# Performance work log

Measured on AMD Instinct MI355X. Metric: run time of the kernel, lower is better.

The kernel has to match this reference:

```python
import math
import jax
import jax.numpy as jnp
from jax import lax


D_MODEL = 1024
BATCH = 8
SEQ = 4096
DEPTH = 2

GRID_W = 64
CTX_LEN = 256
HEAD_DIM = 64
ATTN_W = D_MODEL // 2
N_Q_HEADS = ATTN_W // HEAD_DIM
N_KV_HEADS = max(1, N_Q_HEADS // 4)
GQA_GROUP = N_Q_HEADS // N_KV_HEADS
KV_W = N_KV_HEADS * HEAD_DIM
ROPE_AXIS_DIM = HEAD_DIM // 2
ROPE_THETA = 10000.0
Q_BLOCK = 128
FOURIER_W = D_MODEL // 4
FOURIER_GROUPS = 4
FOURIER_GROUP_DIM = FOURIER_W // FOURIER_GROUPS
HYENA_W = D_MODEL - ATTN_W - FOURIER_W
HYENA_BANDS = 16
HYENA_EMB = 1 + 2 * HYENA_BANDS
HYENA_FILTER_W = 64
HYENA_FAST_DECAY = 0.3
HYENA_SLOW_DECAY = 1.5
HYENA_TARGET = 1e-2
MIX_W = ATTN_W + FOURIER_W + HYENA_W
Q0 = 0
K0 = ATTN_W
V0 = K0 + KV_W
F0 = V0 + KV_W
H0 = F0 + FOURIER_W
IN_W = H0 + 3 * HYENA_W
D_FF = int(math.ceil(8 * D_MODEL / 3 / 128)) * 128
NORM_EPS = 1e-6


def rmsnorm(x, g):
    xf = x.astype(jnp.float32)
    y = xf * lax.rsqrt(jnp.mean(xf * xf, axis=-1, keepdims=True) + NORM_EPS)
    return (y * g.astype(jnp.float32)).astype(x.dtype)


def dwconv3(u, w, b):
    up = jnp.pad(u, ((0, 0), (1, 1), (0, 0)))
    return up[:, :-2] * w[0] + up[:, 1:-1] * w[1] + up[:, 2:] * w[2] + b


def rope2d(x, ang_r, ang_c):
    def rot(xa, ang):
        cos = jnp.cos(ang)[:, None, :].astype(xa.dtype)
        sin = jnp.sin(ang)[:, None, :].astype(xa.dtype)
        x1, x2 = jnp.split(xa, 2, axis=-1)
        return jnp.concatenate([x1 * cos - x2 * sin, x2 * cos + x1 * sin], axis=-1)
    xr, xc = jnp.split(x, 2, axis=-1)
    return jnp.concatenate([rot(xr, ang_r), rot(xc, ang_c)], axis=-1)


def attend(q, k, v):
    s = jnp.einsum('bqhgd,bkhd->bhgqk', q, k).astype(jnp.float32) * (HEAD_DIM ** -0.5)
    p = jax.nn.softmax(s, axis=-1).astype(v.dtype)
    return jnp.einsum('bhgqk,bkhd->bqhgd', p, v)


def blocked_attention(q, k, v):
    B, L = q.shape[0], q.shape[1]
    nb = L // Q_BLOCK
    qb = q.reshape(B, nb, Q_BLOCK, N_KV_HEADS, GQA_GROUP, HEAD_DIM).swapaxes(0, 1)
    ob = lax.map(lambda qq: attend(qq, k, v), qb)
    return ob.swapaxes(0, 1).reshape(B, L, ATTN_W)


def fourier_mix(f, w):
    B, L, _ = f.shape
    fg = f.astype(jnp.float32).reshape(B, L, FOURIER_GROUPS, FOURIER_GROUP_DIM)
    y = jnp.fft.fft2(fg, axes=(1, 3), norm='ortho').real.astype(f.dtype)
    return y.reshape(B, L, FOURIER_W) @ w


def hyena_filter(L, w1, b1, fr1, w2, b2, fr2, w3):
    f32 = jnp.float32
    t = jnp.linspace(0.0, 1.0, L, dtype=f32)[:, None]
    bands = jnp.linspace(1e-4, HYENA_BANDS - 1, HYENA_BANDS, dtype=f32)
    ang = (2.0 * math.pi) * jnp.arange(L, dtype=f32)[:, None] / L * bands[None, :]
    z = jnp.concatenate([t, jnp.cos(ang), -jnp.sin(ang)], axis=-1)
    h = jnp.sin(fr1.astype(f32) * (z @ w1.astype(f32) + b1.astype(f32)))
    h = jnp.sin(fr2.astype(f32) * (h @ w2.astype(f32) + b2.astype(f32)))
    h = h @ w3.astype(f32)
    deltas = jnp.abs(jnp.linspace(math.log(HYENA_TARGET) / HYENA_SLOW_DECAY,
                                  math.log(HYENA_TARGET) / HYENA_FAST_DECAY, HYENA_W, dtype=f32))
    decay = jnp.exp(-t * deltas[None, :])
    h_fwd = h[:, :HYENA_W] * decay
    h_bwd = h[:, HYENA_W:] * decay
    two = jnp.concatenate([h_fwd, jnp.zeros((1, HYENA_W), f32), h_bwd[:0:-1]], axis=0)
    return two / jnp.sum(jnp.abs(two), axis=0, keepdims=True)


def hyena_longconv(u, filt, bias):
    L = u.shape[1]
    n = 2 * L
    uf = jnp.fft.rfft(u.astype(jnp.float32), n=n, axis=1)
    kf = jnp.fft.rfft(filt, n=n, axis=0)
    y = jnp.fft.irfft(uf * kf[None], n=n, axis=1)[:, :L]
    return (y + u.astype(jnp.float32) * bias.astype(jnp.float32)).astype(u.dtype)


def hyena_mix(p, conv_w, conv_b, filt, bias):
    uc = dwconv3(p, conv_w, conv_b)
    x0, x1, v = jnp.split(uc, 3, axis=-1)
    return x0 * hyena_longconv(x1 * v, filt, bias)


def conv_ffn(h, w_up, w_c, b_c, w_down):
    u = dwconv3(h @ w_up, w_c, b_c)
    gate, val = jnp.split(u, 2, axis=-1)
    return (jax.nn.silu(gate) * val) @ w_down


def setup_inputs(seed: int = 0) -> dict:
    key = jax.random.key(seed)
    ks = jax.random.split(key, 32)
    f32 = jnp.float32

    def nrm(k, shape, scale):
        return jax.random.normal(k, shape, f32) * scale

    def gain(k, shape):
        return 1.0 + 0.05 * jax.random.normal(k, shape, f32)

    return {
        'x': nrm(ks[0], (BATCH, SEQ, D_MODEL), 1.0),
        'c': nrm(ks[1], (BATCH, D_MODEL), 1.0),
        'ctx': nrm(ks[2], (BATCH, CTX_LEN, D_MODEL), 1.0),
        'c_ctx': nrm(ks[3], (D_MODEL,), 1.0),
        'w_mod': nrm(ks[4], (DEPTH, D_MODEL, 6 * D_MODEL), 0.5 * D_MODEL ** -0.5),
        'b_mod': nrm(ks[5], (DEPTH, 6 * D_MODEL), 0.02),
        'g_pre_mix': gain(ks[6], (DEPTH, D_MODEL)),
        'g_post_mix': gain(ks[7], (DEPTH, D_MODEL)),
        'g_pre_ffn': gain(ks[8], (DEPTH, D_MODEL)),
        'g_post_ffn': gain(ks[9], (DEPTH, D_MODEL)),
        'w_in': nrm(ks[10], (DEPTH, D_MODEL, IN_W), D_MODEL ** -0.5),
        'g_q': gain(ks[11], (DEPTH, HEAD_DIM)),
        'g_k': gain(ks[12], (DEPTH, HEAD_DIM)),
        'w_fourier': nrm(ks[13], (DEPTH, FOURIER_W, FOURIER_W), FOURIER_W ** -0.5),
        'w_hy_conv': nrm(ks[14], (DEPTH, 3, 3 * HYENA_W), 3 ** -0.5),
        'b_hy_conv': nrm(ks[15], (DEPTH, 3 * HYENA_W), 0.02),
        'hy_w1': nrm(ks[16], (DEPTH, HYENA_EMB, HYENA_FILTER_W), HYENA_EMB ** -0.5),
        'hy_b1': nrm(ks[17], (DEPTH, HYENA_FILTER_W), 0.1),
        'hy_fr1': gain(ks[18], (DEPTH, HYENA_FILTER_W)),
        'hy_w2': nrm(ks[19], (DEPTH, HYENA_FILTER_W, HYENA_FILTER_W), HYENA_FILTER_W ** -0.5),
        'hy_b2': nrm(ks[20], (DEPTH, HYENA_FILTER_W), 0.1),
        'hy_fr2': gain(ks[21], (DEPTH, HYENA_FILTER_W)),
        'hy_w3': nrm(ks[22], (DEPTH, HYENA_FILTER_W, 2 * HYENA_W), HYENA_FILTER_W ** -0.5),
        'hy_bias': nrm(ks[23], (DEPTH, HYENA_W), 0.1),
        'w_out': nrm(ks[24], (DEPTH, MIX_W, D_MODEL), MIX_W ** -0.5),
        'w_up': nrm(ks[25], (DEPTH, D_MODEL, 2 * D_FF), D_MODEL ** -0.5),
        'w_ffn_conv': nrm(ks[26], (DEPTH, 3, 2 * D_FF), 3 ** -0.5),
        'b_ffn_conv': nrm(ks[27], (DEPTH, 2 * D_FF), 0.02),
        'w_down': nrm(ks[28], (DEPTH, D_FF, D_MODEL), D_FF ** -0.5),
    }


def reference(x, c, ctx, c_ctx, w_mod, b_mod, g_pre_mix, g_post_mix, g_pre_ffn, g_post_ffn,
              w_in, g_q, g_k, w_fourier, w_hy_conv, b_hy_conv, hy_w1, hy_b1, hy_fr1,
              hy_w2, hy_b2, hy_fr2, hy_w3, hy_bias, w_out, w_up, w_ffn_conv, b_ffn_conv, w_down):
    B, L, _ = x.shape
    C = ctx.shape[1]
    ROWS = L // GRID_W
    row = jnp.repeat(jnp.arange(ROWS, dtype=jnp.float32), GRID_W)
    col = jnp.tile(jnp.arange(GRID_W, dtype=jnp.float32), ROWS)
    inv = ROPE_THETA ** (-jnp.arange(0, ROPE_AXIS_DIM, 2, dtype=jnp.float32) / ROPE_AXIS_DIM)
    ang_r = row[:, None] * inv[None, :]
    ang_c = col[:, None] * inv[None, :]

    for i in range(DEPTH):
        last = i == DEPTH - 1
        mod_x = (jax.nn.silu(c) @ w_mod[i] + b_mod[i])[:, None, :]
        mod_c = (jax.nn.silu(c_ctx) @ w_mod[i] + b_mod[i])[None, None, :]
        sh1, sc1, ga1, sh2, sc2, ga2 = jnp.split(mod_x, 6, axis=-1)
        csh1, csc1, cga1, csh2, csc2, cga2 = jnp.split(mod_c, 6, axis=-1)
        hy_params = (hy_w1[i], hy_b1[i], hy_fr1[i], hy_w2[i], hy_b2[i], hy_fr2[i], hy_w3[i])

        hx = rmsnorm(x, g_pre_mix[i]) * (1.0 + sc1) + sh1
        hc = rmsnorm(ctx, g_pre_mix[i]) * (1.0 + csc1) + csh1
        px = hx @ w_in[i]
        pc = hc @ (w_in[i][:, K0:F0] if last else w_in[i])
        pc_kv = pc if last else pc[..., K0:F0]

        kc = rmsnorm(pc_kv[..., :KV_W].reshape(B, C, N_KV_HEADS, HEAD_DIM), g_k[i])
        vc = pc_kv[..., KV_W:].reshape(B, C, N_KV_HEADS, HEAD_DIM)
        q = rope2d(rmsnorm(px[..., Q0:K0].reshape(B, L, N_Q_HEADS, HEAD_DIM), g_q[i]), ang_r, ang_c)
        k = rope2d(rmsnorm(px[..., K0:V0].reshape(B, L, N_KV_HEADS, HEAD_DIM), g_k[i]), ang_r, ang_c)
        v = px[..., V0:F0].reshape(B, L, N_KV_HEADS, HEAD_DIM)
        k_all = jnp.concatenate([kc, k], axis=1)
        v_all = jnp.concatenate([vc, v], axis=1)
        attn_x = blocked_attention(q.reshape(B, L, N_KV_HEADS, GQA_GROUP, HEAD_DIM), k_all, v_all)
        four_x = fourier_mix(px[..., F0:H0], w_fourier[i])
        hy_x = hyena_mix(px[..., H0:], w_hy_conv[i], b_hy_conv[i], hyena_filter(L, *hy_params), hy_bias[i])
        mix_x = jnp.concatenate([attn_x, four_x, hy_x], axis=-1) @ w_out[i]
        x = x + ga1 * rmsnorm(mix_x, g_post_mix[i])

        if not last:
            qc = rmsnorm(pc[..., Q0:K0].reshape(B, C, N_Q_HEADS, HEAD_DIM), g_q[i])
            attn_c = attend(qc.reshape(B, C, N_KV_HEADS, GQA_GROUP, HEAD_DIM), kc, vc).reshape(B, C, ATTN_W)
            four_c = fourier_mix(pc[..., F0:H0], w_fourier[i])
            hy_c = hyena_mix(pc[..., H0:], w_hy_conv[i], b_hy_conv[i], hyena_filter(C, *hy_params), hy_bias[i])
            mix_c = jnp.concatenate([attn_c, four_c, hy_c], axis=-1) @ w_out[i]
            ctx = ctx + cga1 * rmsnorm(mix_c, g_post_mix[i])

        fx = rmsnorm(x, g_pre_ffn[i]) * (1.0 + sc2) + sh2
        yx = conv_ffn(fx, w_up[i], w_ffn_conv[i], b_ffn_conv[i], w_down[i])
        x = x + ga2 * rmsnorm(yx, g_post_ffn[i])
        if not last:
            fc = rmsnorm(ctx, g_pre_ffn[i]) * (1.0 + csc2) + csh2
            yc = conv_ffn(fc, w_up[i], w_ffn_conv[i], b_ffn_conv[i], w_down[i])
            ctx = ctx + cga2 * rmsnorm(yc, g_post_ffn[i])

    return x
```

## Files before the change

### kernel.hip

```cpp
#define MK_REP 0
#include <hip/hip_runtime.h>
#include <hip/hip_cooperative_groups.h>
#include <hip/hip_bf16.h>
#include <cstdio>
#include <cstdint>
#include <cmath>
namespace cg = cooperative_groups;
__device__ __forceinline__ int mk_tid() { int t = threadIdx.x; asm volatile("" : "+v"(t)); return t; }
namespace pg8 {
#define PG8_LAS __attribute__((address_space(3)))
typedef unsigned short bf16_t;
typedef short bf16x8 __attribute__((ext_vector_type(8)));
typedef float f32x4 __attribute__((ext_vector_type(4)));
typedef unsigned u32x4 __attribute__((ext_vector_type(4)));
constexpr int BM = 256, BK = 64, HALF = 128, HTB = HALF * BK * 2  , STAGE_BYTES = 8 * HTB, NXCD = 8, WGM = 8;

__host__ __device__ __forceinline__ int lds_byte(int r, int c) { const int st = (r >> 4) * 2 + (c >> 5), rr = r & 15, cc = c & 31, ob = rr * 64 + cc * 2; return st * 1024 + (ob ^ (((ob >> 9) & 1) << 5)); }
__host__ __device__ __forceinline__ void stage_rc(int b, int& R, int& C) { const int st = b / 1024, sb = b % 1024, swz = sb ^ (((sb >> 9) & 1) << 5); R = (st >> 1) * 16 + swz / 64; C = (st & 1) * 32 + (swz % 64) / 2; }
__host__ __device__ __forceinline__ int perm32(int rho) { const int n = rho >> 4, i = rho & 15; return 8 * (i >> 2) + 4 * n + (i & 3); }

struct Unit { int pm, pn; };
struct Gemm { const bf16_t* A; const bf16_t* Bt; int M, N, K; };

struct StaticOrder {
// ... 729 lines not shown
        }
#pragma unroll
        for (int e = 0; e < RR; ++e) d[PADI(base + e * stride)] = v[e];
    }
    __syncthreads();
}
template <int LOGN> __device__ __forceinline__ void fft_fwd(LAS f32x2* d, const LAS f32x2* tw, int tid) {
    if constexpr (LOGN == 13) { fft_pass<13, 4, false>(d, tw, 0, tid); fft_pass<13, 4, false>(d, tw, 4, tid); fft_pass<13, 4, false>(d, tw, 8, tid); fft_pass<13, 1, false>(d, tw, 12, tid); }
    else { fft_pass<9, 4, false>(d, tw, 0, tid); fft_pass<9, 4, false>(d, tw, 4, tid); fft_pass<9, 1, false>(d, tw, 8, tid); }
}
template <int LOGN> __device__ __forceinline__ void fft_inv(LAS f32x2* d, const LAS f32x2* tw, int tid) {
    if constexpr (LOGN == 13) { fft_pass<13, 1, true>(d, tw, 12, tid); fft_pass<13, 4, true>(d, tw, 8, tid); fft_pass<13, 4, true>(d, tw, 4, tid); fft_pass<13, 4, true>(d, tw, 0, tid); }
    else { fft_pass<9, 1, true>(d, tw, 8, tid); fft_pass<9, 4, true>(d, tw, 4, tid); fft_pass<9, 4, true>(d, tw, 0, tid); }
}
template <int LOGN> __device__ __forceinline__ void load_tw(LAS f32x2* tw, const f32x2* g, int tid) {
    for (int i = tid; i < (1 << (LOGN - 1)); i += 512) tw[i] = g[i];
}

template <int LOGN> __device__ __forceinline__ void kf_job(LAS unsigned char* lds, const float* hrawT, const f32x2* twg, f32x2* kf, int ch, int tid) {
    constexpr int N = 1 << LOGN, T = N / 2;
    LAS f32x2* d = (LAS f32x2*)lds; LAS f32x2* tw = (LAS f32x2*)(lds + FFT_TW_OFF); LAS float* red = (LAS float*)(lds + FFT_RED_OFF);
    load_tw<LOGN>(tw, twg, tid);
    float s = 0.f;
    for (int n = tid; n < N; n += 512) {
        float v;
        if (n < T) v = hrawT[(size_t)ch * T + n]; else if (n == T) v = 0.f; else v = hrawT[(size_t)(256 + ch) * T + (N - n)];
        d[PADI(n)] = (f32x2){v, 0.f}; s += fabsf(v);
    }
    s = wave_sum(s);
    if ((tid & 63) == 0) red[tid >> 6] = s;
    __syncthreads();
    float tot = 0.f;
#pragma unroll
    for (int i = 0; i < 8; ++i) tot += red[i];
    const float inv = 1.0f / tot;
    for (int n = tid; n < N; n += 512) { f32x2 v = d[PADI(n)]; v.x *= inv; d[PADI(n)] = v; }
    __syncthreads();
    fft_fwd<LOGN>(d, tw, tid);
    for (int n = tid; n < N; n += 512) kf[(size_t)ch * N + n] = d[PADI(n)];
    __syncthreads();
}

template <int LOGN> __device__ __forceinline__ void hyena_job(LAS unsigned char* lds, const bf16_t* PTall, const f32x2* twg, const f32x2* kf, const float* wc, const float* bc, const float* hbias,
                                                            bf16_t* MIXp, int rowbase, int bp, int ch, int tid) {
    constexpr int N = 1 << LOGN, T = N / 2, PER = (T + 511) / 512;
    LAS f32x2* d = (LAS f32x2*)lds; LAS f32x2* tw = (LAS f32x2*)(lds + FFT_TW_OFF);
    load_tw<LOGN>(tw, twg, tid);
    const float w10 = wc[256 + ch], w11 = wc[768 + 256 + ch], w12 = wc[1536 + 256 + ch], b1 = bc[256 + ch];
    const float w20 = wc[512 + ch], w21 = wc[768 + 512 + ch], w22 = wc[1536 + 512 + ch], b2 = bc[512 + ch];
    const float w00 = wc[ch], w01 = wc[768 + ch], w02 = wc[1536 + ch], b0 = bc[ch];
    const float hb = hbias[ch];
    f32x2 ukeep[PER];
#pragma unroll
    for (int i = 0; i < PER; ++i) {
        const int t = tid + 512 * i;
        f32x2 u = (f32x2){0.f, 0.f};
        if (t < T) {
#pragma unroll
            for (int bb = 0; bb < 2; ++bb) {
                const bf16_t* p1 = PTall + ((size_t)(2 * bp + bb) * 768 + 256 + ch) * T; const bf16_t* p2 = PTall + ((size_t)(2 * bp + bb) * 768 + 512 + ch) * T;
                const float a_m = t > 0 ? bf2f(p1[t - 1]) : 0.f, a_0 = bf2f(p1[t]), a_p = t < T - 1 ? bf2f(p1[t + 1]) : 0.f;
                const float c_m = t > 0 ? bf2f(p2[t - 1]) : 0.f, c_0 = bf2f(p2[t]), c_p = t < T - 1 ? bf2f(p2[t + 1]) : 0.f;
                const float x1 = a_m * w10 + a_0 * w11 + a_p * w12 + b1, vv = c_m * w20 + c_0 * w21 + c_p * w22 + b2;
                if (bb == 0) u.x = x1 * vv; else u.y = x1 * vv;
            }
            d[PADI(t)] = u; d[PADI(t + T)] = (f32x2){0.f, 0.f};
        }
        ukeep[i] = u;
    }
    __syncthreads();
    fft_fwd<LOGN>(d, tw, tid);
    for (int n = tid; n < N; n += 512) { const f32x2 a = d[PADI(n)], k = kf[(size_t)ch * N + n]; d[PADI(n)] = (f32x2){a.x * k.x - a.y * k.y, a.x * k.y + a.y * k.x}; }
    __syncthreads();
    fft_inv<LOGN>(d, tw, tid);
    const float sc = 1.0f / (float)N;
#pragma unroll
    for (int i = 0; i < PER; ++i) {
        const int t = tid + 512 * i;
        if (t < T) {
            const f32x2 y = d[PADI(t)] * sc; const f32x2 u = ukeep[i];
#pragma unroll
            for (int bb = 0; bb < 2; ++bb) {
                const bf16_t* p0 = PTall + ((size_t)(2 * bp + bb) * 768 + ch) * T;
                const float a_m = t > 0 ? bf2f(p0[t - 1]) : 0.f, a_0 = bf2f(p0[t]), a_p = t < T - 1 ? bf2f(p0[t + 1]) : 0.f;
                const float x0 = a_m * w00 + a_0 * w01 + a_p * w02 + b0;
                const float yy = bb == 0 ? y.x : y.y, uu = bb == 0 ? u.x : u.y;
                MIXp[(size_t)(rowbase + (2 * bp + bb) * T + t) * MIXK + 1024 + ch] = (bf16_t)f2bf(x0 * (yy + uu * hb));
            }
        }
    }
    __syncthreads();
}

__device__ __forceinline__ void norm_rows(int gw, int NGW, int lane, int nrows, const float* xl_in, const float* xc_in, float* xl_out, float* xc_out,
                                          const bf16_t* Y, const float* gpost, const float* modA, int ga_off,
                                          bf16_t* XN, const float* gpre, const float* modB, int sc_off, int sh_off) {
    for (int row = gw; row < nrows; row += NGW) {
        const bool isctx = row >= ML; const int mb = isctx ? 8 : (row >> 12);
        const float* xin = isctx ? xc_in + (size_t)(row - ML) * DM : xl_in + (size_t)row * DM;
        f32x4 v[4];
#pragma unroll
        for (int j = 0; j < 4; ++j) v[j] = *(const f32x4*)(xin + 4 * lane + 256 * j);
        if (Y) {
            f32x4 y[4]; float s = 0.f;
#pragma unroll
            for (int j = 0; j < 4; ++j) { const u32x2 w = *(const u32x2*)(Y + (size_t)row * DM + 4 * lane + 256 * j); y[j] = (f32x4){bflo(w.x), bfhi(w.x), bflo(w.y), bfhi(w.y)};
                s += (y[j].x * y[j].x + y[j].y * y[j].y) + (y[j].z * y[j].z + y[j].w * y[j].w); }
            const float rstd = rsqrtf(wave_sum(s) * (1.0f / DM) + EPS);
            float* xo = isctx ? xc_out + (size_t)(row - ML) * DM : xl_out + (size_t)row * DM;
#pragma unroll
            for (int j = 0; j < 4; ++j) { const f32x4 g = *(const f32x4*)(gpost + 4 * lane + 256 * j); const f32x4 ga = *(const f32x4*)(modA + (size_t)mb * 6144 + ga_off + 4 * lane + 256 * j);
                v[j] = v[j] + ga * (y[j] * rstd * g); *(f32x4*)(xo + 4 * lane + 256 * j) = v[j]; }
        }
        if (XN) {
            float s = 0.f;
#pragma unroll
            for (int j = 0; j < 4; ++j) s += (v[j].x * v[j].x + v[j].y * v[j].y) + (v[j].z * v[j].z + v[j].w * v[j].w);
            const float rstd = rsqrtf(wave_sum(s) * (1.0f / DM) + EPS);
#pragma unroll
            for (int j = 0; j < 4; ++j) { const f32x4 g = *(const f32x4*)(gpre + 4 * lane + 256 * j); const f32x4 sc = *(const f32x4*)(modB + (size_t)mb * 6144 + sc_off + 4 * lane + 256 * j);
                const f32x4 sh = *(const f32x4*)(modB + (size_t)mb * 6144 + sh_off + 4 * lane + 256 * j);
                const f32x4 o = (v[j] * rstd * g) * (1.0f + sc) + sh; u32x2 w; w.x = pk2(o.x, o.y); w.y = pk2(o.z, o.w);
                *(u32x2*)(XN + (size_t)row * DM + 4 * lane + 256 * j) = w; }
        }
    }
}

__device__ __forceinline__ void glu_pass(int blk, int nblk, int tid, int r0, int nrows, const bf16_t* U, bf16_t* G, const float* wc, const float* bc) {
    const int nitems = nrows / 8;
    for (int it = blk; it < nitems; it += nblk) {
        for (int p = tid; p < 8 * 352; p += 512) {
            const int rl = it * 8 + p / 352, vc = p % 352, j0 = vc * 8; const int r = r0 + rl;
            int t, len; if (r >= ML) { t = (r - ML) & (CL - 1); len = CL; } else { t = r & (SL - 1); len = SL; }
            const bool hm = t > 0, hp = t < len - 1;
            const bf16_t* ur = U + (size_t)rl * UPW + j0;
            const u32x4 z4 = (u32x4){0u, 0u, 0u, 0u};
            const u32x4 g0 = *(const u32x4*)ur, gm = hm ? *(const u32x4*)(ur - UPW) : z4, gp = hp ? *(const u32x4*)(ur + UPW) : z4;
            const u32x4 v0 = *(const u32x4*)(ur + DFF), vm = hm ? *(const u32x4*)(ur + DFF - UPW) : z4, vp = hp ? *(const u32x4*)(ur + DFF + UPW) : z4;
            unsigned outw[4];
#pragma unroll
            for (int q = 0; q < 4; ++q) {
                float res[2];
#pragma unroll
                for (int h = 0; h < 2; ++h) {
                    const int j = j0 + 2 * q + h;
                    const float a_m = h ? bfhi(gm[q]) : bflo(gm[q]), a_0 = h ? bfhi(g0[q]) : bflo(g0[q]), a_p = h ? bfhi(gp[q]) : bflo(gp[q]);
                    const float c_m = h ? bfhi(vm[q]) : bflo(vm[q]), c_0 = h ? bfhi(v0[q]) : bflo(v0[q]), c_p = h ? bfhi(vp[q]) : bflo(vp[q]);
                    const float cg = a_m * wc[j] + a_0 * wc[UPW + j] + a_p * wc[2 * UPW + j] + bc[j];
                    const float cv = c_m * wc[DFF + j] + c_0 * wc[UPW + DFF + j] + c_p * wc[2 * UPW + DFF + j] + bc[DFF + j];
                    const float sg = cg / (1.0f + __expf(-cg));
                    res[h] = sg * cv;
                }
                outw[q] = pk2(res[0], res[1]);
            }
            *(u32x4*)(G + (size_t)rl * DFF + j0) = (u32x4){outw[0], outw[1], outw[2], outw[3]};
        }
    }
}

__device__ __forceinline__ void transpose_item(const float* W, int ldw, bf16_t* WT, int ldt, int nblk, int item, LAS float* scr, int lane, bool remap = false) {
    const int kb = item / nblk, nb = item % nblk, k0 = 64 * kb, n0 = 32 * nb;
    int n0d = n0;
    if (remap) { if (n0 < DFF) n0d = 256 * (n0 >> 7) + (n0 & 127); else { const int c = n0 - DFF; n0d = 256 * (c >> 7) + 128 + (c & 127); } }
#pragma unroll 8
    for (int i = 0; i < 32; ++i) { const int kk = 2 * i + (lane >> 5); scr[kk * 33 + (lane & 31)] = W[(size_t)(k0 + kk) * ldw + n0 + (lane & 31)]; }
    asm volatile("s_waitcnt lgkmcnt(0)" ::: "memory");
    const int c = lane & 7;
#pragma unroll
    for (int j = 0; j < 4; ++j) { const int n = (lane >> 3) + 8 * j; const LAS float* s = scr + (8 * c) * 33 + n;
        u32x4 o; o.x = pk2(s[0 * 33], s[1 * 33]); o.y = pk2(s[2 * 33], s[3 * 33]); o.z = pk2(s[4 * 33], s[5 * 33]); o.w = pk2(s[6 * 33], s[7 * 33]);
        *(u32x4*)(WT + (size_t)(n0d + n) * ldt + k0 + 8 * c) = o; }
    asm volatile("s_waitcnt lgkmcnt(0)" ::: "memory");
}
}

using namespace mk;
typedef const __attribute__((address_space(4))) Params* KP;
__device__ __forceinline__ KP kp_get() { KP p = (KP)__builtin_amdgcn_kernarg_segment_ptr(); asm volatile("" : "+s"(p)); return p; }
#ifndef MK_REP
#define MK_REP 0
#endif
#define REP(k) for (int rep_ = 0; rep_ < 1 + ((MK_REP >> (k)) & 1); ++rep_)
#ifndef MK_EN
#define MK_EN 0xffff
#endif
#define EN(k) if constexpr ((MK_EN >> (k)) & 1)
constexpr int LDS_BYTES = 159744;
constexpr int XCH_OFF = 131072;
// ... 67 lines not shown
    }
    __syncthreads();
}

__device__ __forceinline__ bf16_t* wlayer(unsigned char* ws, int l, size_t off) { return (bf16_t*)(ws + WS_W + (size_t)l * W_LAYER + off); }
constexpr size_t OFF_WIN = 0, OFF_WOUT = 4 * MiB, OFF_WUP = 7 * MiB, OFF_WDOWN = 18 * MiB;

__device__ __forceinline__ void setup0(KP pp, LAS unsigned char* lds, int tid, int lane, int wave) {
    unsigned char* ws = pp->ws;
    {
        LAS float* scr = (LAS float*)(lds + wave * 16384);
        const int gw = blockIdx.x * 8 + wave, NGW = gridDim.x * 8;
        constexpr int I_IN = 16 * 56, I_UP = 16 * 176, I_DN = 44 * 32, I_OA = 8 * 32, I_OH = 4 * 32, I_L = I_IN + I_UP + I_DN + I_OA + I_OH;
        for (int it = gw; it < 2 * I_L; it += NGW) {
            const int l = it / I_L; int r = it % I_L;
            if (r < I_IN) { transpose_item(pp->in[I_WIN] + (size_t)l * DM * INW, INW, wlayer(ws, l, OFF_WIN), DM, 56, r, scr, lane); continue; } r -= I_IN;
            if (r < I_UP) { transpose_item(pp->in[I_WUP] + (size_t)l * DM * UPW, UPW, wlayer(ws, l, OFF_WUP), DM, 176, r, scr, lane, true); continue; } r -= I_UP;
            if (r < I_DN) { transpose_item(pp->in[I_WDOWN] + (size_t)l * DFF * DM, DM, wlayer(ws, l, OFF_WDOWN), DFF, 32, r, scr, lane); continue; } r -= I_DN;
            if (r < I_OA) { transpose_item(pp->in[I_WOUT] + (size_t)l * DM * DM, DM, wlayer(ws, l, OFF_WOUT), MIXK, 32, r, scr, lane); continue; } r -= I_OA;
            transpose_item(pp->in[I_WOUT] + (size_t)l * DM * DM + (size_t)768 * DM, DM, wlayer(ws, l, OFF_WOUT) + 1024, MIXK, 32, r, scr, lane);
        }
    }
    __syncthreads();
    constexpr int N_MOD = 192, N_MLP = 512 + 32 + 512, N_DFT = 4096 + 256, N_T = 1024, N_TAB = 1;
    constexpr int NIT = N_MOD + N_MLP + N_DFT + N_T + N_TAB;
    LAS float* fl = (LAS float*)lds;
    for (int it = blockIdx.x; it < NIT; it += gridDim.x) {
        int r = it;
        if (r < N_MOD) {
            const int l = r / 96, cb = (r % 96) / 8, kc = r % 8;
            for (int idx = tid; idx < 9 * 128; idx += 512) { const int rr = idx / 128, k = idx % 128; const float cv = rr < 8 ? pp->in[I_C][rr * DM + kc * 128 + k] : pp->in[I_CCTX][kc * 128 + k];
                fl[idx] = cv / (1.0f + __expf(-cv)); }
            __syncthreads();
            const int j = cb * 512 + tid; float acc[9];
#pragma unroll
            for (int rr = 0; rr < 9; ++rr) acc[rr] = 0.f;
            const float* wm = pp->in[I_WMOD] + (size_t)l * DM * 6144 + (size_t)(kc * 128) * 6144 + j;
            for (int k = 0; k < 128; ++k) { const float w = wm[(size_t)k * 6144];
#pragma unroll
                for (int rr = 0; rr < 9; ++rr) acc[rr] += fl[rr * 128 + k] * w; }
            float* mp = (float*)(ws + WS_MODP) + ((size_t)(l * 8 + kc) * 9) * 6144 + j;
#pragma unroll
            for (int rr = 0; rr < 9; ++rr) mp[(size_t)rr * 6144] = acc[rr];
            __syncthreads();
            continue;
        }
        r -= N_MOD;
        if (r < N_MLP) {
            int l, which, t0;
            if (r < 512) { l = 0; which = 0; t0 = r * 8; } else if (r < 544) { l = 0; which = 1; t0 = (r - 512) * 8; } else { l = 1; which = 0; t0 = (r - 544) * 8; }
            const int T = which ? CL : SL;
            LAS float* Z = fl; LAS float* H1 = fl + 8 * 36; LAS float* H2 = H1 + 512;
            if (tid < 128) { const int p = tid >> 4, i = tid & 15; const int t = t0 + p; const float band = 1e-4f + (float)i * ((15.0f - 1e-4f) / 15.0f);
                const float ang = ((6.2831855f * (float)t) / (float)T) * band; Z[p * 36 + 1 + i] = cosf(ang); Z[p * 36 + 17 + i] = -sinf(ang);
                if (i == 0) Z[p * 36] = (float)t / (float)(T - 1); }
            __syncthreads();
            { const int p = tid >> 6, j = tid & 63; const float* w1 = pp->in[I_HW1] + (size_t)l * 33 * 64; float s = pp->in[I_HB1][l * 64 + j];
              for (int i = 0; i < 33; ++i) s += Z[p * 36 + i] * w1[i * 64 + j];
              H1[p * 64 + j] = sinf(pp->in[I_HFR1][l * 64 + j] * s); }
            __syncthreads();
            { const int p = tid >> 6, j = tid & 63; const float* w2 = pp->in[I_HW2] + (size_t)l * 64 * 64; float s = pp->in[I_HB2][l * 64 + j];
              for (int i = 0; i < 64; ++i) s += H1[p * 64 + i] * w2[i * 64 + j];
              H2[p * 64 + j] = sinf(pp->in[I_HFR2][l * 64 + j] * s); }
            __syncthreads();
            { const int j = tid; const float* w3 = pp->in[I_HW3] + (size_t)l * 64 * 512 + j; float acc[8];
#pragma unroll
              for (int p = 0; p < 8; ++p) acc[p] = 0.f;
              for (int i = 0; i < 64; ++i) { const float w = w3[(size_t)i * 512];
#pragma unroll
                  for (int p = 0; p < 8; ++p) acc[p] += H2[p * 64 + i] * w; }
              const float da = -3.0701134573253944f, db = -15.350567286626972f;
              const float delta = fabsf(da + (float)(j & 255) * ((db - da) / 255.0f));
              float* hr = (float*)(ws + WS_HRAW) + (which ? (size_t)2 * 512 * SL : (size_t)l * 512 * SL) + (size_t)j * T + t0;
#pragma unroll
              for (int p = 0; p < 8; ++p) hr[p] = acc[p] * expf(-Z[p * 36] * delta); }
            __syncthreads();
            continue;
        }
        r -= N_MLP;
        if (r < N_DFT) {
            if (r < 4096) { bf16_t* row = (bf16_t*)(ws + WS_ADFT) + (size_t)r * 4096; const bool isS = r > 2048; const int k = isS ? r - 2048 : r;
                for (int t = tid; t < 4096; t += 512) { const int idx = (k * t) & 4095; const float x = (float)idx * (1.0f / 2048.0f); const float v = (isS ? sinpif(x) : cospif(x)) * (1.0f / 512.0f); row[t] = (bf16_t)f2bf(v); } }
            else { const int rr = r - 4096; bf16_t* row = (bf16_t*)(ws + WS_ADFTC) + (size_t)rr * 256; const bool isS = rr > 128; const int k = isS ? rr - 128 : rr;
                if (tid < 256) { const int idx = (k * tid) & 255; const float x = (float)idx * (1.0f / 128.0f); const float v = (isS ? sinpif(x) : cospif(x)) * (1.0f / 128.0f); row[tid] = (bf16_t)f2bf(v); } }
            continue;
        }
        r -= N_DFT;
        if (r < N_T) {
            const int l = r >> 9, kk = r & 511; const bool isS = kk >= 256; const int gc = kk & 255, g = gc >> 6, c = gc & 63;
            if (tid < 256) { const float* wf = pp->in[I_WF] + (size_t)l * 256 * 256 + (size_t)(g * 64) * 256 + tid; float s = 0.f;
                for (int m = 0; m < 64; ++m) { const float x = (float)((m * c) & 63) * (1.0f / 32.0f); const float tr = isS ? -sinpif(x) : cospif(x); s += tr * wf[(size_t)m * 256]; }
                ((float*)(ws + WS_T))[((size_t)l * 512 + kk) * 256 + tid] = s; }
            continue;
        }
        { f32x2* tw = (f32x2*)(ws + WS_TW);
          for (int i = tid; i < 4096; i += 512) { const float x = (float)i * (1.0f / 4096.0f); tw[i] = (f32x2){cospif(x), -sinpif(x)}; }
          f32x2* tw2 = (f32x2*)(ws + WS_TW + 65536);
          if (tid < 256) { const float x = (float)tid * (1.0f / 256.0f); tw2[tid] = (f32x2){cospif(x), -sinpif(x)}; }
          float* rope = (float*)(ws + WS_TW + 131072);
          for (int i = tid; i < 1024; i += 512) { const int p = i >> 4, q = i & 15; const float inv = powf(10000.0f, -(float)q / 16.0f); const float a = (float)p * inv; rope[i] = cosf(a); rope[1024 + i] = sinf(a); } }
    }
}

__device__ __forceinline__ void setup1(KP pp, LAS unsigned char* lds, int tid) {
    unsigned char* ws = pp->ws;
    { const int gt = blockIdx.x * 512 + tid, NGT = gridDim.x * 512;
      for (int idx = gt; idx < 2 * 9 * 6144; idx += NGT) { const int l = idx / (9 * 6144), rj = idx % (9 * 6144), j = rj % 6144; float s = pp->in[I_BMOD][l * 6144 + j];
#pragma unroll
          for (int kc = 0; kc < 8; ++kc) s += ((const float*)(ws + WS_MODP))[((size_t)(l * 8 + kc) * 9) * 6144 + rj];
          ((float*)(ws + WS_MOD))[idx] = s; } }
    constexpr int N_KF = 768, N_W2 = 2048;
    LAS float* fl = (LAS float*)lds;
    for (int it = blockIdx.x; it < N_KF + N_W2; it += gridDim.x) {
        if (it < N_KF) {
            if (it < 512) { const int l = it >> 8, ch = it & 255;
                kf_job<13>(lds, (const float*)(ws + WS_HRAW) + (size_t)l * 512 * SL, (const f32x2*)(ws + WS_TW), (f32x2*)(ws + WS_KF) + (size_t)l * 256 * 8192, ch, tid); }
            else { const int ch = it - 512;
                kf_job<9>(lds, (const float*)(ws + WS_HRAW) + (size_t)2 * 512 * SL, (const f32x2*)(ws + WS_TW + 65536), (f32x2*)(ws + WS_KFC), ch, tid); }
            continue;
        }
        const int r = it - N_KF; const int l = r >> 10, kk = (r >> 1) & 511, nh = r & 1;
        if (tid < 256) fl[tid] = ((const float*)(ws + WS_T))[((size_t)l * 512 + kk) * 256 + tid];
        __syncthreads();
        { const int n = nh * 512 + tid; const float* wo = pp->in[I_WOUT] + (size_t)l * DM * DM + (size_t)512 * DM + n; float s = 0.f;
          for (int j = 0; j < 256; ++j) s += fl[j] * wo[(size_t)j * DM];
          wlayer(ws, l, OFF_WOUT)[(size_t)n * MIXK + 512 + kk] = (bf16_t)f2bf(s); }
        __syncthreads();
    }
}

__global__ void __launch_bounds__(512, 2) mega_fwd(Params P) {
    extern __shared__ __attribute__((aligned(16))) unsigned char lds_raw[];
    LAS unsigned char* lds = (LAS unsigned char*)lds_raw;
    { volatile LAS unsigned* m0 = (volatile LAS unsigned*)(lds + MISC_OFF); if (threadIdx.x < 32) m0[threadIdx.x] = 0u; }
    __syncthreads();
    XcdBarrier xbar;
    { KP pb = kp_get(); xbar = xcd_barrier_post((unsigned*)(pb->ws + WS_CTL) + 4096, (volatile LAS unsigned*)(lds + MISC_OFF) + 8);
      if (pb->ph_lo < 0) cg::this_grid().sync(); }
    int ph = 0;
#define PH_BEGIN { KP pp = kp_get(); const int lo = pp->ph_lo, hi = pp->ph_hi; if (ph >= lo && ph < hi) { unsigned char* ws = pp->ws; const int tid = mk_tid(), lane = tid & 63, wave = __builtin_amdgcn_readfirstlane(tid >> 6); const int G = gridDim.x, gw = blockIdx.x * 8 + wave, NGW = G * 8; (void)lane; (void)gw; (void)NGW; PTRS
#define PH_END   if (ph + 1 < hi) xcd_barrier(xbar); } } ++ph;
#define PTRS \
    bf16_t* XN = (bf16_t*)(ws + WS_XN); bf16_t* Qb = (bf16_t*)(ws + WS_Q); bf16_t* Kb = (bf16_t*)(ws + WS_K); bf16_t* Vb = (bf16_t*)(ws + WS_V); \
    bf16_t* fT = (bf16_t*)(ws + WS_FT); bf16_t* fTc = (bf16_t*)(ws + WS_FTC); bf16_t* PT = (bf16_t*)(ws + WS_PT); bf16_t* PTc = (bf16_t*)(ws + WS_PTC); \
    bf16_t* MIXb = (bf16_t*)(ws + WS_MIX); bf16_t* Ub = (bf16_t*)(ws + WS_U); bf16_t* Gb = (bf16_t*)(ws + WS_G); \
    float* CX = (float*)(ws + WS_CX); const float* MOD = (const float*)(ws + WS_MOD); \
    const float* rope = (const float*)(ws + WS_TW + 131072); \
    volatile LAS int* misc = (volatile LAS int*)(lds + MISC_OFF); \
    (void)XN; (void)Qb; (void)Kb; (void)Vb; (void)fT; (void)fTc; (void)PT; (void)PTc; (void)MIXb; (void)Ub; (void)Gb; (void)CX; (void)MOD; (void)rope; (void)misc;

    REP(6) { PH_BEGIN EN(0) setup0(pp, lds, tid, lane, wave); PH_END --ph; } ++ph;
    REP(6) { PH_BEGIN EN(1) setup1(pp, lds, tid); PH_END --ph; } ++ph;
    PH_BEGIN EN(2) norm_rows(gw, NGW, lane, MT, pp->in[I_X], pp->in[I_CTX], nullptr, nullptr, nullptr, nullptr, nullptr, 0, XN, pp->in[I_GPREMIX], MOD, 1024, 0); PH_END

    for (int l = 0; l < 2; ++l) {
        const bool last = (l == 1);
        const int MR = last ? ML : MT;
        PH_BEGIN {
            pg8::Gemm g{XN, wlayer(ws, l, OFF_WIN), MT, INW, DM}; pg8::StaticOrder S; S.init(MT, INW, G, (int)blockIdx.x);
            EpiInProj E{Qb, Kb, Vb, fT, fTc, PT, PTc, pp->in[I_GQ] + l * 64, pp->in[I_GK] + l * 64, rope, (LAS float*)(lds + XCH_OFF)};
            REP(0) EN(3) pg8::gemm_phase<EpiInProj, pg8::StaticOrder, true, true>(lds, g, S, E);
        } PH_END
        PH_BEGIN {
            const int nF = last ? 128 : 136, nA = last ? 1024 : 1088, nH1 = last ? 1024 : 2048, nH = nH1 * (1 + ((MK_REP >> 7) & 1));
            for (;;) {
                KP pq = kp_get(); unsigned char* wq = pq->ws; const int tq = mk_tid();
                if (tq == 0) misc[0] = (int)atomicAdd((unsigned*)(wq + WS_CTL) + 64 * (1 + l), 1u);
                __syncthreads();
                int it = misc[0];
                __syncthreads();
                if (it >= nF + nA + nH) break;
                bf16_t* MIXq = (bf16_t*)(wq + WS_MIX);
                if (it < nF) {
                    if (it < 128) { pg8::Gemm g{(const bf16_t*)(wq + WS_ADFT), (const bf16_t*)(wq + WS_FT), 4096, 2048, 4096}; OneUnit S{it >> 3, it & 7}; EpiFourier E{MIXq, 2048, 0, SL};
                        REP(3) EN(4) pg8::gemm_phase<EpiFourier, OneUnit, false, true>(lds, g, S, E); }
                    else { pg8::Gemm g{(const bf16_t*)(wq + WS_ADFTC), (const bf16_t*)(wq + WS_FTC), 256, 2048, 256}; OneUnit S{0, it - 128}; EpiFourier E{MIXq, 128, ML, CL};
// ... 72 lines not shown
```

Baseline: 3.649 ms.

## Vectorize hyena loads, batch setup weight products, use cosine LDS table

The hyena job now loads 8 contiguous bf16 values per thread with one vector load and computes all three conv streams at once, so the x0 stream is no longer re-read after the inverse FFT. The filter spectrum is prefetched into registers before the FFT. Setup code also changes: DFT and Fourier twiddle values come from a cosine lookup table in LDS instead of sinpif/cospif calls, the W_out fold produces 8 output columns per item with packed stores, and several small MLP loops hoist their weights into registers. norm_rows is restructured for a multi-row variant, but it still processes one row at a time, and REP macro tags change.

```diff
diff --git a/kernel.hip b/kernel.hip
--- a/kernel.hip
+++ b/kernel.hip
@@ -775,11 +775,13 @@
     LAS f32x2* d = (LAS f32x2*)lds; LAS f32x2* tw = (LAS f32x2*)(lds + FFT_TW_OFF); LAS float* red = (LAS float*)(lds + FFT_RED_OFF);
     load_tw<LOGN>(tw, twg, tid);
     float s = 0.f;
-    for (int n = tid; n < N; n += 512) {
-        float v;
-        if (n < T) v = hrawT[(size_t)ch * T + n]; else if (n == T) v = 0.f; else v = hrawT[(size_t)(256 + ch) * T + (N - n)];
-        d[PADI(n)] = (f32x2){v, 0.f}; s += fabsf(v);
-    }
+    { constexpr int NI = (N + 511) / 512; float hv[NI];
+#pragma unroll
+      for (int i = 0; i < NI; ++i) { const int n = tid + 512 * i; float v = 0.f;
+          if (n < N) { if (n < T) v = hrawT[(size_t)ch * T + n]; else if (n > T) v = hrawT[(size_t)(256 + ch) * T + (N - n)]; }
+          hv[i] = v; }
+#pragma unroll
+      for (int i = 0; i < NI; ++i) { const int n = tid + 512 * i; if (n < N) { d[PADI(n)] = (f32x2){hv[i], 0.f}; s += fabsf(hv[i]); } } }
     s = wave_sum(s);
     if ((tid & 63) == 0) red[tid >> 6] = s;
     __syncthreads();
@@ -796,49 +798,66 @@
 
 template <int LOGN> __device__ __forceinline__ void hyena_job(LAS unsigned char* lds, const bf16_t* PTall, const f32x2* twg, const f32x2* kf, const float* wc, const float* bc, const float* hbias,
                                                             bf16_t* MIXp, int rowbase, int bp, int ch, int tid) {
-    constexpr int N = 1 << LOGN, T = N / 2, PER = (T + 511) / 512;
+    constexpr int N = 1 << LOGN, T = N / 2;
+    constexpr int VEC = (T >= 4096) ? 8 : 1;
+    constexpr int NKF = (N + 511) / 512;
     LAS f32x2* d = (LAS f32x2*)lds; LAS f32x2* tw = (LAS f32x2*)(lds + FFT_TW_OFF);
     load_tw<LOGN>(tw, twg, tid);
+    f32x2 kfr[NKF];
+#pragma unroll
+    for (int i = 0; i < NKF; ++i) { const int n = tid + 512 * i; kfr[i] = (n < N) ? kf[(size_t)ch * N + n] : (f32x2){0.f, 0.f}; }
     const float w10 = wc[256 + ch], w11 = wc[768 + 256 + ch], w12 = wc[1536 + 256 + ch], b1 = bc[256 + ch];
     const float w20 = wc[512 + ch], w21 = wc[768 + 512 + ch], w22 = wc[1536 + 512 + ch], b2 = bc[512 + ch];
     const float w00 = wc[ch], w01 = wc[768 + ch], w02 = wc[1536 + ch], b0 = bc[ch];
     const float hb = hbias[ch];
-    f32x2 ukeep[PER];
-#pragma unroll
-    for (int i = 0; i < PER; ++i) {
-        const int t = tid + 512 * i;
-        f32x2 u = (f32x2){0.f, 0.f};
-        if (t < T) {
-#pragma unroll
-            for (int bb = 0; bb < 2; ++bb) {
-                const bf16_t* p1 = PTall + ((size_t)(2 * bp + bb) * 768 + 256 + ch) * T; const bf16_t* p2 = PTall + ((size_t)(2 * bp + bb) * 768 + 512 + ch) * T;
-                const float a_m = t > 0 ? bf2f(p1[t - 1]) : 0.f, a_0 = bf2f(p1[t]), a_p = t < T - 1 ? bf2f(p1[t + 1]) : 0.f;
-                const float c_m = t > 0 ? bf2f(p2[t - 1]) : 0.f, c_0 = bf2f(p2[t]), c_p = t < T - 1 ? bf2f(p2[t + 1]) : 0.f;
-                const float x1 = a_m * w10 + a_0 * w11 + a_p * w12 + b1, vv = c_m * w20 + c_0 * w21 + c_p * w22 + b2;
-                if (bb == 0) u.x = x1 * vv; else u.y = x1 * vv;
+    const int t0 = tid * VEC; const bool act = t0 < T;
+    float raw[2][3][VEC + 2];
+#pragma unroll
+    for (int bb = 0; bb < 2; ++bb)
+#pragma unroll
+        for (int st = 0; st < 3; ++st) {
+            const bf16_t* p = PTall + ((size_t)(2 * bp + bb) * 768 + st * 256 + ch) * T;
+            if (act) {
+                if constexpr (VEC == 8) { const u32x4 w = *(const u32x4*)(p + t0);
+                    raw[bb][st][1] = bflo(w.x); raw[bb][st][2] = bfhi(w.x); raw[bb][st][3] = bflo(w.y); raw[bb][st][4] = bfhi(w.y);
+                    raw[bb][st][5] = bflo(w.z); raw[bb][st][6] = bfhi(w.z); raw[bb][st][7] = bflo(w.w); raw[bb][st][8] = bfhi(w.w); }
+                else raw[bb][st][1] = bf2f(p[t0]);
+                raw[bb][st][0] = t0 > 0 ? bf2f(p[t0 - 1]) : 0.f;
+                raw[bb][st][VEC + 1] = (t0 + VEC < T) ? bf2f(p[t0 + VEC]) : 0.f;
+            } else {
+#pragma unroll
+                for (int i = 0; i < VEC + 2; ++i) raw[bb][st][i] = 0.f;
             }
-            d[PADI(t)] = u; d[PADI(t + T)] = (f32x2){0.f, 0.f};
+        }
+    f32x2 ukeep[VEC]; float x0k[2][VEC];
+#pragma unroll
+    for (int i = 0; i < VEC; ++i) {
+        f32x2 u;
+#pragma unroll
+        for (int bb = 0; bb < 2; ++bb) {
+            const float x1 = raw[bb][1][i] * w10 + raw[bb][1][i + 1] * w11 + raw[bb][1][i + 2] * w12 + b1;
+            const float vv = raw[bb][2][i] * w20 + raw[bb][2][i + 1] * w21 + raw[bb][2][i + 2] * w22 + b2;
+            x0k[bb][i] = raw[bb][0][i] * w00 + raw[bb][0][i + 1] * w01 + raw[bb][0][i + 2] * w02 + b0;
+            if (bb == 0) u.x = x1 * vv; else u.y = x1 * vv;
         }
         ukeep[i] = u;
+        if (act) { d[PADI(t0 + i)] = u; d[PADI(t0 + i + T)] = (f32x2){0.f, 0.f}; }
     }
     __syncthreads();
     fft_fwd<LOGN>(d, tw, tid);
-    for (int n = tid; n < N; n += 512) { const f32x2 a = d[PADI(n)], k = kf[(size_t)ch * N + n]; d[PADI(n)] = (f32x2){a.x * k.x - a.y * k.y, a.x * k.y + a.y * k.x}; }
+#pragma unroll
+    for (int i = 0; i < NKF; ++i) { const int n = tid + 512 * i; if (n < N) { const f32x2 a = d[PADI(n)], k = kfr[i]; d[PADI(n)] = (f32x2){a.x * k.x - a.y * k.y, a.x * k.y + a.y * k.x}; } }
     __syncthreads();
     fft_inv<LOGN>(d, tw, tid);
     const float sc = 1.0f / (float)N;
-#pragma unroll
-    for (int i = 0; i < PER; ++i) {
-        const int t = tid + 512 * i;
-        if (t < T) {
-            const f32x2 y = d[PADI(t)] * sc; const f32x2 u = ukeep[i];
+    if (act) {
+#pragma unroll
+        for (int i = 0; i < VEC; ++i) {
+            const f32x2 y = d[PADI(t0 + i)] * sc; const f32x2 u = ukeep[i];
 #pragma unroll
             for (int bb = 0; bb < 2; ++bb) {
-                const bf16_t* p0 = PTall + ((size_t)(2 * bp + bb) * 768 + ch) * T;
-                const float a_m = t > 0 ? bf2f(p0[t - 1]) : 0.f, a_0 = bf2f(p0[t]), a_p = t < T - 1 ? bf2f(p0[t + 1]) : 0.f;
-                const float x0 = a_m * w00 + a_0 * w01 + a_p * w02 + b0;
                 const float yy = bb == 0 ? y.x : y.y, uu = bb == 0 ? u.x : u.y;
-                MIXp[(size_t)(rowbase + (2 * bp + bb) * T + t) * MIXK + 1024 + ch] = (bf16_t)f2bf(x0 * (yy + uu * hb));
+                MIXp[(size_t)(rowbase + (2 * bp + bb) * T + t0 + i) * MIXK + 1024 + ch] = (bf16_t)f2bf(x0k[bb][i] * (yy + uu * hb));
             }
         }
     }
@@ -848,33 +867,60 @@
 __device__ __forceinline__ void norm_rows(int gw, int NGW, int lane, int nrows, const float* xl_in, const float* xc_in, float* xl_out, float* xc_out,
                                           const bf16_t* Y, const float* gpost, const float* modA, int ga_off,
                                           bf16_t* XN, const float* gpre, const float* modB, int sc_off, int sh_off) {
-    for (int row = gw; row < nrows; row += NGW) {
-        const bool isctx = row >= ML; const int mb = isctx ? 8 : (row >> 12);
-        const float* xin = isctx ? xc_in + (size_t)(row - ML) * DM : xl_in + (size_t)row * DM;
-        f32x4 v[4];
-#pragma unroll
-        for (int j = 0; j < 4; ++j) v[j] = *(const f32x4*)(xin + 4 * lane + 256 * j);
+    constexpr int NR = 1;
+    for (int row0 = gw; row0 < nrows; row0 += NR * NGW) {
+        f32x4 v[NR][4]; u32x2 yw[NR][4]; bool ok[NR]; int mb[NR]; bool isc[NR]; int rowi[NR];
+#pragma unroll
+        for (int q = 0; q < NR; ++q) {
+            const int row = row0 + q * NGW; ok[q] = row < nrows; rowi[q] = ok[q] ? row : row0;
+            isc[q] = rowi[q] >= ML; mb[q] = isc[q] ? 8 : (rowi[q] >> 12);
+            const float* xin = isc[q] ? xc_in + (size_t)(rowi[q] - ML) * DM : xl_in + (size_t)rowi[q] * DM;
+#pragma unroll
+            for (int j = 0; j < 4; ++j) v[q][j] = *(const f32x4*)(xin + 4 * lane + 256 * j);
+            if (Y) {
+#pragma unroll
+                for (int j = 0; j < 4; ++j) yw[q][j] = *(const u32x2*)(Y + (size_t)rowi[q] * DM + 4 * lane + 256 * j);
+            }
+        }
         if (Y) {
-            f32x4 y[4]; float s = 0.f;
-#pragma unroll
-            for (int j = 0; j < 4; ++j) { const u32x2 w = *(const u32x2*)(Y + (size_t)row * DM + 4 * lane + 256 * j); y[j] = (f32x4){bflo(w.x), bfhi(w.x), bflo(w.y), bfhi(w.y)};
-                s += (y[j].x * y[j].x + y[j].y * y[j].y) + (y[j].z * y[j].z + y[j].w * y[j].w); }
-            const float rstd = rsqrtf(wave_sum(s) * (1.0f / DM) + EPS);
-            float* xo = isctx ? xc_out + (size_t)(row - ML) * DM : xl_out + (size_t)row * DM;
-#pragma unroll
-            for (int j = 0; j < 4; ++j) { const f32x4 g = *(const f32x4*)(gpost + 4 * lane + 256 * j); const f32x4 ga = *(const f32x4*)(modA + (size_t)mb * 6144 + ga_off + 4 * lane + 256 * j);
-                v[j] = v[j] + ga * (y[j] * rstd * g); *(f32x4*)(xo + 4 * lane + 256 * j) = v[j]; }
+            float s[NR];
+#pragma unroll
+            for (int q = 0; q < NR; ++q) { s[q] = 0.f;
+#pragma unroll
+                for (int j = 0; j < 4; ++j) { const float a = bflo(yw[q][j].x), b = bfhi(yw[q][j].x), c = bflo(yw[q][j].y), d = bfhi(yw[q][j].y); s[q] += (a * a + b * b) + (c * c + d * d); } }
+#pragma unroll
+            for (int o = 1; o < 64; o <<= 1) {
+#pragma unroll
+                for (int q = 0; q < NR; ++q) s[q] += __shfl_xor(s[q], o); }
+#pragma unroll
+            for (int q = 0; q < NR; ++q) {
+                const float rstd = rsqrtf(s[q] * (1.0f / DM) + EPS);
+                float* xo = isc[q] ? xc_out + (size_t)(rowi[q] - ML) * DM : xl_out + (size_t)rowi[q] * DM;
+#pragma unroll
+                for (int j = 0; j < 4; ++j) { const f32x4 g = *(const f32x4*)(gpost + 4 * lane + 256 * j); const f32x4 ga = *(const f32x4*)(modA + (size_t)mb[q] * 6144 + ga_off + 4 * lane + 256 * j);
+                    const f32x4 y = (f32x4){bflo(yw[q][j].x), bfhi(yw[q][j].x), bflo(yw[q][j].y), bfhi(yw[q][j].y)};
+                    v[q][j] = v[q][j] + ga * (y * rstd * g); if (ok[q]) *(f32x4*)(xo + 4 * lane + 256 * j) = v[q][j]; }
+            }
         }
         if (XN) {
-            float s = 0.f;
-#pragma unroll
-            for (int j = 0; j < 4; ++j) s += (v[j].x * v[j].x + v[j].y * v[j].y) + (v[j].z * v[j].z + v[j].w * v[j].w);
-            const float rstd = rsqrtf(wave_sum(s) * (1.0f / DM) + EPS);
-#pragma unroll
-            for (int j = 0; j < 4; ++j) { const f32x4 g = *(const f32x4*)(gpre + 4 * lane + 256 * j); const f32x4 sc = *(const f32x4*)(modB + (size_t)mb * 6144 + sc_off + 4 * lane + 256 * j);
-                const f32x4 sh = *(const f32x4*)(modB + (size_t)mb * 6144 + sh_off + 4 * lane + 256 * j);
-                const f32x4 o = (v[j] * rstd * g) * (1.0f + sc) + sh; u32x2 w; w.x = pk2(o.x, o.y); w.y = pk2(o.z, o.w);
-                *(u32x2*)(XN + (size_t)row * DM + 4 * lane + 256 * j) = w; }
+            float s[NR];
+#pragma unroll
+            for (int q = 0; q < NR; ++q) { s[q] = 0.f;
+#pragma unroll
+                for (int j = 0; j < 4; ++j) s[q] += (v[q][j].x * v[q][j].x + v[q][j].y * v[q][j].y) + (v[q][j].z * v[q][j].z + v[q][j].w * v[q][j].w); }
+#pragma unroll
+            for (int o = 1; o < 64; o <<= 1) {
+#pragma unroll
+                for (int q = 0; q < NR; ++q) s[q] += __shfl_xor(s[q], o); }
+#pragma unroll
+            for (int q = 0; q < NR; ++q) {
+                const float rstd = rsqrtf(s[q] * (1.0f / DM) + EPS);
+#pragma unroll
+                for (int j = 0; j < 4; ++j) { const f32x4 g = *(const f32x4*)(gpre + 4 * lane + 256 * j); const f32x4 sc = *(const f32x4*)(modB + (size_t)mb[q] * 6144 + sc_off + 4 * lane + 256 * j);
+                    const f32x4 sh = *(const f32x4*)(modB + (size_t)mb[q] * 6144 + sh_off + 4 * lane + 256 * j);
+                    const f32x4 o = (v[q][j] * rstd * g) * (1.0f + sc) + sh; u32x2 w; w.x = pk2(o.x, o.y); w.y = pk2(o.z, o.w);
+                    if (ok[q]) *(u32x2*)(XN + (size_t)rowi[q] * DM + 4 * lane + 256 * j) = w; }
+            }
         }
     }
 }
@@ -915,8 +961,11 @@
     const int kb = item / nblk, nb = item % nblk, k0 = 64 * kb, n0 = 32 * nb;
     int n0d = n0;
     if (remap) { if (n0 < DFF) n0d = 256 * (n0 >> 7) + (n0 & 127); else { const int c = n0 - DFF; n0d = 256 * (c >> 7) + 128 + (c & 127); } }
-#pragma unroll 8
-    for (int i = 0; i < 32; ++i) { const int kk = 2 * i + (lane >> 5); scr[kk * 33 + (lane & 31)] = W[(size_t)(k0 + kk) * ldw + n0 + (lane & 31)]; }
+    float tv[32];
+#pragma unroll
+    for (int i = 0; i < 32; ++i) tv[i] = W[(size_t)(k0 + 2 * i + (lane >> 5)) * ldw + n0 + (lane & 31)];
+#pragma unroll
+    for (int i = 0; i < 32; ++i) scr[(2 * i + (lane >> 5)) * 33 + (lane & 31)] = tv[i];
     asm volatile("s_waitcnt lgkmcnt(0)" ::: "memory");
     const int c = lane & 7;
 #pragma unroll
@@ -1030,9 +1079,9 @@
         }
     }
     __syncthreads();
-    constexpr int N_MOD = 192, N_MLP = 512 + 32 + 512, N_DFT = 4096 + 256, N_T = 1024, N_TAB = 1;
+    constexpr int N_MOD = 192, N_MLP = 512 + 32 + 512, N_DFT = 4096 + 256, N_T = 512, N_TAB = 1;
     constexpr int NIT = N_MOD + N_MLP + N_DFT + N_T + N_TAB;
-    LAS float* fl = (LAS float*)lds;
+    LAS float* fl = (LAS float*)lds; bool tab_ready = false;
     for (int it = blockIdx.x; it < NIT; it += gridDim.x) {
         int r = it;
         if (r < N_MOD) {
@@ -1044,6 +1093,7 @@
 #pragma unroll
             for (int rr = 0; rr < 9; ++rr) acc[rr] = 0.f;
             const float* wm = pp->in[I_WMOD] + (size_t)l * DM * 6144 + (size_t)(kc * 128) * 6144 + j;
+#pragma unroll 16
             for (int k = 0; k < 128; ++k) { const float w = wm[(size_t)k * 6144];
 #pragma unroll
                 for (int rr = 0; rr < 9; ++rr) acc[rr] += fl[rr * 128 + k] * w; }
@@ -1064,19 +1114,31 @@
                 if (i == 0) Z[p * 36] = (float)t / (float)(T - 1); }
             __syncthreads();
             { const int p = tid >> 6, j = tid & 63; const float* w1 = pp->in[I_HW1] + (size_t)l * 33 * 64; float s = pp->in[I_HB1][l * 64 + j];
-              for (int i = 0; i < 33; ++i) s += Z[p * 36 + i] * w1[i * 64 + j];
+              float wr_[33];
+#pragma unroll
+              for (int i = 0; i < 33; ++i) wr_[i] = w1[i * 64 + j];
+#pragma unroll
+              for (int i = 0; i < 33; ++i) s += Z[p * 36 + i] * wr_[i];
               H1[p * 64 + j] = sinf(pp->in[I_HFR1][l * 64 + j] * s); }
             __syncthreads();
             { const int p = tid >> 6, j = tid & 63; const float* w2 = pp->in[I_HW2] + (size_t)l * 64 * 64; float s = pp->in[I_HB2][l * 64 + j];
-              for (int i = 0; i < 64; ++i) s += H1[p * 64 + i] * w2[i * 64 + j];
+              float wr_[64];
+#pragma unroll
+              for (int i = 0; i < 64; ++i) wr_[i] = w2[i * 64 + j];
+#pragma unroll
+              for (int i = 0; i < 64; ++i) s += H1[p * 64 + i] * wr_[i];
               H2[p * 64 + j] = sinf(pp->in[I_HFR2][l * 64 + j] * s); }
             __syncthreads();
             { const int j = tid; const float* w3 = pp->in[I_HW3] + (size_t)l * 64 * 512 + j; float acc[8];
 #pragma unroll
               for (int p = 0; p < 8; ++p) acc[p] = 0.f;
-              for (int i = 0; i < 64; ++i) { const float w = w3[(size_t)i * 512];
-#pragma unroll
-                  for (int p = 0; p < 8; ++p) acc[p] += H2[p * 64 + i] * w; }
+              float wr_[64];
+#pragma unroll
+              for (int i = 0; i < 64; ++i) wr_[i] = w3[(size_t)i * 512];
+#pragma unroll
+              for (int i = 0; i < 64; ++i) {
+#pragma unroll
+                  for (int p = 0; p < 8; ++p) acc[p] += H2[p * 64 + i] * wr_[i]; }
               const float da = -3.0701134573253944f, db = -15.350567286626972f;
               const float delta = fabsf(da + (float)(j & 255) * ((db - da) / 255.0f));
               float* hr = (float*)(ws + WS_HRAW) + (which ? (size_t)2 * 512 * SL : (size_t)l * 512 * SL) + (size_t)j * T + t0;
@@ -1087,18 +1149,23 @@
         }
         r -= N_MLP;
         if (r < N_DFT) {
-            if (r < 4096) { bf16_t* row = (bf16_t*)(ws + WS_ADFT) + (size_t)r * 4096; const bool isS = r > 2048; const int k = isS ? r - 2048 : r;
-                for (int t = tid; t < 4096; t += 512) { const int idx = (k * t) & 4095; const float x = (float)idx * (1.0f / 2048.0f); const float v = (isS ? sinpif(x) : cospif(x)) * (1.0f / 512.0f); row[t] = (bf16_t)f2bf(v); } }
-            else { const int rr = r - 4096; bf16_t* row = (bf16_t*)(ws + WS_ADFTC) + (size_t)rr * 256; const bool isS = rr > 128; const int k = isS ? rr - 128 : rr;
-                if (tid < 256) { const int idx = (k * tid) & 255; const float x = (float)idx * (1.0f / 128.0f); const float v = (isS ? sinpif(x) : cospif(x)) * (1.0f / 128.0f); row[tid] = (bf16_t)f2bf(v); } }
+            LAS float* ctab = (LAS float*)(lds + 65536);
+            if (!tab_ready) { for (int q = tid; q < 4096; q += 512) ctab[q] = cospif((float)q * (1.0f / 2048.0f)) * (1.0f / 512.0f); tab_ready = true; __syncthreads(); }
+            if (r < 4096) { bf16_t* row = (bf16_t*)(ws + WS_ADFT) + (size_t)r * 4096; const bool isS = r > 2048; const int k = isS ? r - 2048 : r; const int sh = isS ? 3072 : 0;
+                for (int t = tid * 2; t < 4096; t += 1024) { const float v0 = ctab[((k * t) + sh) & 4095], v1 = ctab[((k * (t + 1)) + sh) & 4095]; *(unsigned*)(row + t) = pk2(v0, v1); } }
+            else { const int rr = r - 4096; bf16_t* row = (bf16_t*)(ws + WS_ADFTC) + (size_t)rr * 256; const bool isS = rr > 128; const int k = isS ? rr - 128 : rr; const int sh = isS ? 3072 : 0;
+                if (tid < 256) { const float v = ctab[(((k * tid) & 255) * 16 + sh) & 4095] * 4.0f; row[tid] = (bf16_t)f2bf(v); } }
             continue;
         }
         r -= N_DFT;
         if (r < N_T) {
-            const int l = r >> 9, kk = r & 511; const bool isS = kk >= 256; const int gc = kk & 255, g = gc >> 6, c = gc & 63;
-            if (tid < 256) { const float* wf = pp->in[I_WF] + (size_t)l * 256 * 256 + (size_t)(g * 64) * 256 + tid; float s = 0.f;
-                for (int m = 0; m < 64; ++m) { const float x = (float)((m * c) & 63) * (1.0f / 32.0f); const float tr = isS ? -sinpif(x) : cospif(x); s += tr * wf[(size_t)m * 256]; }
-                ((float*)(ws + WS_T))[((size_t)l * 512 + kk) * 256 + tid] = s; }
+            LAS float* ctab = (LAS float*)(lds + 65536);
+            if (!tab_ready) { for (int q = tid; q < 4096; q += 512) ctab[q] = cospif((float)q * (1.0f / 2048.0f)) * (1.0f / 512.0f); tab_ready = true; __syncthreads(); }
+            const int rr2 = 2 * r + (tid >> 8); const int l = rr2 >> 9, kk = rr2 & 511; const bool isS = kk >= 256; const int gc = kk & 255, g = gc >> 6, c = gc & 63; const int j = tid & 255;
+            const float* wf = pp->in[I_WF] + (size_t)l * 256 * 256 + (size_t)(g * 64) * 256 + j; float s = 0.f;
+#pragma unroll 16
+            for (int m = 0; m < 64; ++m) { const int q = ((m * c) & 63) * 64; const float tr = isS ? -ctab[(q + 3072) & 4095] : ctab[q]; s += tr * wf[(size_t)m * 256]; }
+            ((float*)(ws + WS_T))[((size_t)l * 512 + kk) * 256 + j] = s * 512.0f;
             continue;
         }
         { f32x2* tw = (f32x2*)(ws + WS_TW);
@@ -1117,7 +1184,7 @@
 #pragma unroll
           for (int kc = 0; kc < 8; ++kc) s += ((const float*)(ws + WS_MODP))[((size_t)(l * 8 + kc) * 9) * 6144 + rj];
           ((float*)(ws + WS_MOD))[idx] = s; } }
-    constexpr int N_KF = 768, N_W2 = 2048;
+    constexpr int N_KF = 768, N_W2 = 256;
     LAS float* fl = (LAS float*)lds;
     for (int it = blockIdx.x; it < N_KF + N_W2; it += gridDim.x) {
         if (it < N_KF) {
@@ -1127,12 +1194,19 @@
                 kf_job<9>(lds, (const float*)(ws + WS_HRAW) + (size_t)2 * 512 * SL, (const f32x2*)(ws + WS_TW + 65536), (f32x2*)(ws + WS_KFC), ch, tid); }
             continue;
         }
-        const int r = it - N_KF; const int l = r >> 10, kk = (r >> 1) & 511, nh = r & 1;
-        if (tid < 256) fl[tid] = ((const float*)(ws + WS_T))[((size_t)l * 512 + kk) * 256 + tid];
+        const int r = it - N_KF; const int l = r >> 7, nh = (r >> 6) & 1, kb = r & 63;
+        for (int idx = tid; idx < 8 * 256; idx += 512) fl[idx] = ((const float*)(ws + WS_T))[((size_t)l * 512 + 8 * kb) * 256 + idx];
         __syncthreads();
-        { const int n = nh * 512 + tid; const float* wo = pp->in[I_WOUT] + (size_t)l * DM * DM + (size_t)512 * DM + n; float s = 0.f;
-          for (int j = 0; j < 256; ++j) s += fl[j] * wo[(size_t)j * DM];
-          wlayer(ws, l, OFF_WOUT)[(size_t)n * MIXK + 512 + kk] = (bf16_t)f2bf(s); }
+        { const int n = nh * 512 + tid; const float* wo = pp->in[I_WOUT] + (size_t)l * DM * DM + (size_t)512 * DM + n; float s[8];
+#pragma unroll
+          for (int q = 0; q < 8; ++q) s[q] = 0.f;
+#pragma unroll 8
+          for (int j = 0; j < 256; ++j) { const float w = wo[(size_t)j * DM];
+#pragma unroll
+              for (int q = 0; q < 8; ++q) s[q] += fl[q * 256 + j] * w; }
+          bf16_t* dst = wlayer(ws, l, OFF_WOUT) + (size_t)n * MIXK + 512 + 8 * kb;
+          u32x4 o; o.x = pk2(s[0], s[1]); o.y = pk2(s[2], s[3]); o.z = pk2(s[4], s[5]); o.w = pk2(s[6], s[7]);
+          *(u32x4*)dst = o; }
         __syncthreads();
     }
 }
@@ -1158,8 +1232,8 @@
     (void)XN; (void)Qb; (void)Kb; (void)Vb; (void)fT; (void)fTc; (void)PT; (void)PTc; (void)MIXb; (void)Ub; (void)Gb; (void)CX; (void)MOD; (void)rope; (void)misc;
 
     REP(6) { PH_BEGIN EN(0) setup0(pp, lds, tid, lane, wave); PH_END --ph; } ++ph;
-    REP(6) { PH_BEGIN EN(1) setup1(pp, lds, tid); PH_END --ph; } ++ph;
-    PH_BEGIN EN(2) norm_rows(gw, NGW, lane, MT, pp->in[I_X], pp->in[I_CTX], nullptr, nullptr, nullptr, nullptr, nullptr, 0, XN, pp->in[I_GPREMIX], MOD, 1024, 0); PH_END
+    REP(8) { PH_BEGIN EN(1) setup1(pp, lds, tid); PH_END --ph; } ++ph;
+    PH_BEGIN REP(9) EN(2) norm_rows(gw, NGW, lane, MT, pp->in[I_X], pp->in[I_CTX], nullptr, nullptr, nullptr, nullptr, nullptr, 0, XN, pp->in[I_GPREMIX], MOD, 1024, 0); PH_END
 
     for (int l = 0; l < 2; ++l) {
         const bool last = (l == 1);
```

Measured after the change: 3.459 ms. 1.05x faster.
